# Kernel tuning notes

Measured on AMD Instinct MI355X. Metric: run time of the kernel, lower is better.

## Reference

```python
"""Hybrid bidirectional encoder trunk: DEPTH layers of parallel head-group token mixing
(differential attention | LongNet dilated sliding-window attention | 2-D neighbourhood attention)
followed by a gated conv-MLP, every sub-layer adaLN-modulated by a per-sequence vector c.

Inputs:  x (BATCH, SEQ, D_MODEL) float32, c (BATCH, D_MODEL) float32, plus per-layer parameters.
Output:  (BATCH, SEQ, D_MODEL) float32.
"""
import math
import jax, jax.numpy as jnp
from jax import lax
import numpy as np

D_MODEL = 1024
BATCH = 2
SEQ = 16384
DEPTH = 2

HEAD_DIM = 64
MIX_WIDTH = D_MODEL
N_HEADS_TOTAL = MIX_WIDTH // HEAD_DIM
N_HEADS_DIFF = N_HEADS_TOTAL // 4
N_HEADS_DIL = (N_HEADS_TOTAL - N_HEADS_DIFF) // 2
N_HEADS_NA = N_HEADS_TOTAL - N_HEADS_DIFF - N_HEADS_DIL
DIFF_QK_DIM = HEAD_DIM // 2
DIL_PATTERNS = ((128, 1), (512, 4), (2048, 16))
GRID_W = 64
NA_KH = 8
NA_KW = 16
D_FF = 2816
CONV_W = 3
ROPE_THETA = 10000.0
Q_BLOCK = 128
EPS = 1e-6
NEG = -1e30


def rms_norm(x, g):
    xf = x.astype(jnp.float32)
    y = xf * lax.rsqrt(jnp.mean(xf * xf, axis=-1, keepdims=True) + EPS)
    return y.astype(x.dtype) * g


def rope(x, pos):
    half = x.shape[-1] // 2
    inv = ROPE_THETA ** (-jnp.arange(half, dtype=jnp.float32) / half)
    ang = pos[..., None] * inv
    cos, sin = jnp.cos(ang), jnp.sin(ang)
    x1 = x[..., :half].astype(jnp.float32)
    x2 = x[..., half:].astype(jnp.float32)
    return jnp.concatenate([x1 * cos - x2 * sin, x2 * cos + x1 * sin], axis=-1).astype(x.dtype)


def diff_attention(q, k, v, diff_lambda, subln_g, layer_idx):
    B, H, S, _, DQK = q.shape
    DH = v.shape[-1]
    lam_init = 0.8 - 0.6 * math.exp(-0.3 * layer_idx)
    lq1, lk1, lq2, lk2 = diff_lambda[0], diff_lambda[1], diff_lambda[2], diff_lambda[3]
    lam = (jnp.exp(jnp.sum(lq1 * lk1).astype(jnp.float32))
           - jnp.exp(jnp.sum(lq2 * lk2).astype(jnp.float32)) + lam_init)
    scale = DQK ** -0.5
    n_blk = S // Q_BLOCK
    qb = q.reshape(B, H, n_blk, Q_BLOCK, 2, DQK).transpose(2, 0, 1, 3, 4, 5)

    def block(qi):
        s = jnp.einsum('bhqmd,bhkmd->bhmqk', qi, k).astype(jnp.float32) * scale
        p = jax.nn.softmax(s, axis=-1)
        a = p[:, :, 0] - lam * p[:, :, 1]
        return jnp.einsum('bhqk,bhkd->bhqd', a.astype(v.dtype), v)

    o = lax.map(block, qb)
    o = o.transpose(1, 2, 0, 3, 4).reshape(B, H, S, DH)
    return rms_norm(o, subln_g) * (1.0 - lam_init)


def banded_window_attention(q, k, v, r):
    lead = q.shape[:-2]
    L, DH = q.shape[-2:]
    n = -(-L // r)
    padl = [(0, 0)] * len(lead)
    qb = jnp.pad(q, padl + [(0, n * r - L), (0, 0)]).reshape(*lead, n, r, DH)

    def key_blocks(t):
        tp = jnp.pad(t, padl + [(r, (n + 1) * r - L), (0, 0)]).reshape(*lead, n + 2, r, DH)
        return jnp.concatenate([tp[..., :-2, :, :], tp[..., 1:-1, :, :], tp[..., 2:, :, :]], axis=-2)

    kb, vb = key_blocks(k), key_blocks(v)
    qi = jnp.arange(r)[:, None]
    kj = jnp.arange(3 * r)[None, :]
    key_pos = jnp.arange(n)[:, None, None] * r - r + kj
    mask = (kj >= qi) & (kj <= qi + 2 * r) & (key_pos >= 0) & (key_pos < L)
    s = jnp.einsum('...nqd,...nkd->...nqk', qb, kb).astype(jnp.float32) * (DH ** -0.5)
    s = jnp.where(mask, s, NEG)
    m = jnp.max(s, axis=-1, keepdims=True)
    p = jnp.exp(s - m)
    den = jnp.sum(p, axis=-1)
    o = jnp.einsum('...nqk,...nkd->...nqd', (p / den[..., None]).astype(v.dtype), vb)
    lse = m[..., 0] + jnp.log(den)
    return o.reshape(*lead, n * r, DH)[..., :L, :], lse.reshape(*lead, n * r)[..., :L]


def dilated_attention(q, k, v):
    B, H, S, DH = q.shape
    outs, lses = [], []
    for window, dil in DIL_PATTERNS:
        r = window // (2 * dil)
        L = S // dil

        def split(t):
            return t.reshape(B, H, L, dil, DH).transpose(0, 1, 3, 2, 4)

        o, lse = banded_window_attention(split(q), split(k), split(v), r)
        outs.append(o.transpose(0, 1, 3, 2, 4).reshape(B, H, S, DH))
        lses.append(lse.transpose(0, 1, 3, 2).reshape(B, H, S))
    w = jax.nn.softmax(jnp.stack(lses, axis=0), axis=0)
    out = jnp.sum(w[..., None] * jnp.stack(outs, axis=0).astype(jnp.float32), axis=0)
    return out.astype(q.dtype)


def neighborhood_attention(q, k, v, rpb):
    B, H, S, DH = q.shape
    rows = S // GRID_W
    kh = min(NA_KH, rows)
    kw = NA_KW
    qg = q.reshape(B, H, rows, GRID_W, DH)
    kg = k.reshape(B, H, rows, GRID_W, DH)
    vg = v.reshape(B, H, rows, GRID_W, DH)
    r = jnp.arange(rows)
    row_start = jnp.clip(r - kh // 2, 0, rows - kh)
    key_rows = row_start[:, None] + jnp.arange(kh)[None, :]
    kr = kg[:, :, key_rows]
    vr = vg[:, :, key_rows]
    col = jnp.arange(GRID_W)
    col_start = jnp.clip(col - kw // 2, 0, GRID_W - kw)
    col_mask = (col[None, :] >= col_start[:, None]) & (col[None, :] < col_start[:, None] + kw)
    dr = key_rows - r[:, None] + (NA_KH - 1)
    dc = jnp.clip(col[None, :] - col[:, None], -(kw - 1), kw - 1) + (NA_KW - 1)
    bias = rpb[:, dr[:, None, :, None], dc[None, :, None, :]]
    s = jnp.einsum('bhrqd,bhrjkd->bhrqjk', qg, kr).astype(jnp.float32) * (DH ** -0.5)
    s = s + bias[None].astype(jnp.float32)
    s = jnp.where(col_mask[:, None, :], s, NEG)
    p = jax.nn.softmax(s.reshape(B, H, rows, GRID_W, kh * GRID_W), axis=-1)
    o = jnp.einsum('bhrqn,bhrnd->bhrqd', p.astype(v.dtype), vr.reshape(B, H, rows, kh * GRID_W, DH))
    return o.reshape(B, H, S, DH)


def hybrid_mixer(h, w_in, diff_lambda, diff_subln, na_rpb, w_out, layer_idx):
    B, S, _ = h.shape
    proj = h @ w_in
    wa, wb, wc = N_HEADS_DIFF * HEAD_DIM, N_HEADS_DIL * HEAD_DIM, N_HEADS_NA * HEAD_DIM
    offs = np.cumsum([wa, wa, wa, wb, wb, wb, wc, wc, wc])[:-1].tolist()
    qa, ka, va, qb, kb, vb, qc, kc, vc = jnp.split(proj, offs, axis=-1)
    pos = jnp.arange(S, dtype=jnp.float32)

    def heads(t, n_h):
        return t.reshape(B, S, n_h, HEAD_DIM).transpose(0, 2, 1, 3)

    def diff_heads(t):
        return t.reshape(B, S, N_HEADS_DIFF, 2, DIFF_QK_DIM).transpose(0, 2, 1, 3, 4)

    def merge(o):
        return o.transpose(0, 2, 1, 3).reshape(B, S, -1)

    o_a = diff_attention(rope(diff_heads(qa), pos[:, None]), rope(diff_heads(ka), pos[:, None]),
                         heads(va, N_HEADS_DIFF), diff_lambda, diff_subln, layer_idx)
    o_b = dilated_attention(rope(heads(qb, N_HEADS_DIL), pos), rope(heads(kb, N_HEADS_DIL), pos),
                            heads(vb, N_HEADS_DIL))
    o_c = neighborhood_attention(heads(qc, N_HEADS_NA), heads(kc, N_HEADS_NA), heads(vc, N_HEADS_NA), na_rpb)
    o = jnp.concatenate([merge(o_a), merge(o_b), merge(o_c)], axis=-1)
    return o @ w_out


def conv_glu_ffn(h, w_up, conv_w, conv_b, w_down):
    S = h.shape[1]
    g, u = jnp.split(h @ w_up, 2, axis=-1)
    pad = CONV_W // 2
    gp = jnp.pad(g, ((0, 0), (pad, pad), (0, 0)))
    gc = conv_b
    for j in range(CONV_W):
        gc = gc + gp[:, j:j + S] * conv_w[j]
    return (jax.nn.silu(gc) * u) @ w_down


def setup_inputs(seed: int = 0) -> dict:
    key = jax.random.key(seed)
    ks = jax.random.split(key, 16)
    D = D_MODEL

    def nrm(k, shape, s):
        return jax.random.normal(k, shape, jnp.float32) * s

    return {
        "x": nrm(ks[0], (BATCH, SEQ, D), 1.0),
        "c": nrm(ks[1], (BATCH, D), 1.0),
        "w_ada": nrm(ks[2], (DEPTH, D, 6 * D), 0.5 * D ** -0.5),
        "b_ada": nrm(ks[3], (DEPTH, 6 * D), 0.02),
        "g_attn": 1.0 + nrm(ks[4], (DEPTH, D), 0.02),
        "w_in": nrm(ks[5], (DEPTH, D, 3 * MIX_WIDTH), D ** -0.5),
        "diff_lambda": nrm(ks[6], (DEPTH, 4, DIFF_QK_DIM), 0.1),
        "diff_subln": 1.0 + nrm(ks[7], (DEPTH, HEAD_DIM), 0.02),
        "na_rpb": nrm(ks[8], (DEPTH, N_HEADS_NA, 2 * NA_KH - 1, 2 * NA_KW - 1), 0.1),
        "w_out": nrm(ks[9], (DEPTH, MIX_WIDTH, D), MIX_WIDTH ** -0.5),
        "g_ffn": 1.0 + nrm(ks[10], (DEPTH, D), 0.02),
        "w_up": nrm(ks[11], (DEPTH, D, 2 * D_FF), D ** -0.5),
        "conv_w": nrm(ks[12], (DEPTH, CONV_W, D_FF), CONV_W ** -0.5),
        "conv_b": nrm(ks[13], (DEPTH, D_FF), 0.02),
        "w_down": nrm(ks[14], (DEPTH, D_FF, D), D_FF ** -0.5),
        "g_final": 1.0 + nrm(ks[15], (D,), 0.02),
    }


def reference(x, c, w_ada, b_ada, g_attn, w_in, diff_lambda, diff_subln, na_rpb, w_out,
              g_ffn, w_up, conv_w, conv_b, w_down, g_final):
    for l in range(DEPTH):
        mod = jax.nn.silu(c) @ w_ada[l] + b_ada[l]
        sh_a, sc_a, gt_a, sh_f, sc_f, gt_f = [m[:, None, :] for m in jnp.split(mod, 6, axis=-1)]
        h = rms_norm(x, g_attn[l]) * (1.0 + sc_a) + sh_a
        x = x + gt_a * hybrid_mixer(h, w_in[l], diff_lambda[l], diff_subln[l], na_rpb[l], w_out[l], l)
        h = rms_norm(x, g_ffn[l]) * (1.0 + sc_f) + sh_f
        x = x + gt_f * conv_glu_ffn(h, w_up[l], conv_w[l], conv_b[l], w_down[l])
    return rms_norm(x, g_final)
```

## Files before the change

### kernel.hip

```cpp
#include <hip/hip_runtime.h>
#include <hip/hip_cooperative_groups.h>
#include <cstdio>
#include <cstring>
namespace cg = cooperative_groups;

#ifndef COOP
#define COOP 1
#endif

#define DI __device__ __forceinline__
#define LAS __attribute__((address_space(3)))
typedef unsigned short u16;
using bf16x8 = __attribute__((ext_vector_type(8))) short;
using s16x4  = __attribute__((ext_vector_type(4))) short;
using f32x16 = __attribute__((ext_vector_type(16))) float;
using f32x4  = __attribute__((ext_vector_type(4))) float;
typedef __bf16 bf2_t __attribute__((ext_vector_type(2)));
typedef float f2_t __attribute__((ext_vector_type(2)));
#define MFMA32(a, b, c) __builtin_amdgcn_mfma_f32_32x32x16_bf16((a), (b), (c), 0, 0, 0)

constexpr int S = 16384, NTOK = 32768, DFF = 2816, NPROJ = 3072;
constexpr int NTHR = 512, NWAVE = 8;
constexpr float LOG2E = 1.4426950408889634f;
constexpr float QSCALE_DIFF = 0.25503486164919736f;
constexpr float QSCALE_64   = 0.18033688011112042f;
constexpr float NEGBIG = -1e30f;
constexpr int LDS_BYTES = 131072;

__device__ const float ROPE_INV16[16] = {
1.000000000e+00f, 5.623413324e-01f, 3.162277639e-01f, 1.778279394e-01f, 1.000000015e-01f, 5.623413250e-02f, 3.162277490e-02f, 1.778279431e-02f, 9.999999776e-03f, 5.623413250e-03f, 3.162277630e-03f, 1.778279431e-03f, 1.000000047e-03f, 5.623413017e-04f, 3.162277571e-04f, 1.778279402e-04f};
__device__ const float ROPE_INV32[32] = {
1.000000000e+00f, 7.498942018e-01f, 5.623413324e-01f, 4.216965139e-01f, 3.162277639e-01f, 2.371373773e-01f, 1.778279394e-01f, 1.333521456e-01f, 1.000000015e-01f, 7.498942316e-02f, 5.623413250e-02f, 4.216964915e-02f, 3.162277490e-02f, 2.371373773e-02f, 1.778279431e-02f, 1.333521400e-02f, 9.999999776e-03f, 7.498942316e-03f, 5.623413250e-03f, 4.216964822e-03f, 3.162277630e-03f, 2.371373819e-03f, 1.778279431e-03f, 1.333521446e-03f, 1.000000047e-03f, 7.498941850e-04f, 5.623413017e-04f, 4.216965172e-04f, 3.162277571e-04f, 2.371373703e-04f, 1.778279402e-04f, 1.333521504e-04f};

struct Params {
  const float *x, *c, *w_ada, *b_ada, *g_attn, *w_in, *diff_lambda, *diff_subln, *na_rpb, *w_out, *g_ffn, *w_up, *conv_w, *conv_b, *w_down, *g_final;
  float* out;
  u16 *wt_in, *wt_out, *wt_up, *wt_down;
  float* mod;
  unsigned* kmax;
  unsigned* bar;
  u16 *h, *o, *proj, *act;
  float lam_init[2];
  int ph_lo, ph_hi;
};

typedef const __attribute__((address_space(4))) Params& KP;
DI const __attribute__((address_space(4))) Params* kp_fresh() {
  const __attribute__((address_space(4))) Params* q = (const __attribute__((address_space(4))) Params*)__builtin_amdgcn_kernarg_segment_ptr();
  asm volatile("" : "+s"(q));
  return q;
}
DI unsigned pack2(float a, float b) { f2_t v = {a, b}; return __builtin_bit_cast(unsigned, __builtin_convertvector(v, bf2_t)); }
DI float bf2f(u16 v) { return __uint_as_float(((unsigned)v) << 16); }
DI float bflo(unsigned v) { return __uint_as_float(v << 16); }
DI float bfhi(unsigned v) { return __uint_as_float(v & 0xffff0000u); }
DI int crow(int i, int hh) { return (i & 3) + 8 * (i >> 2) + 4 * hh; }
DI float exp2_hw(float x) { return __builtin_amdgcn_exp2f(x); }
DI int otid() { int t = threadIdx.x; asm volatile("" : "+v"(t)); return t; }


#define XB_TMO      128
#define XB_XCNT(j)  (256  + 64 * (j))
#define XB_XSUB(j)  (1280 + 64 * (j))
#define XB_XGEN(j)  (2304 + 64 * (j))
#define XB_TOP      3328
#define XB_TOPGEN   3392
#define XCD_BAR_WORDS 3456
#define XB_SPIN_CAP (1u << 21)
DI unsigned xb_ld(unsigned* p)              { return __hip_atomic_load(p, __ATOMIC_RELAXED, __HIP_MEMORY_SCOPE_AGENT); }
DI unsigned xb_add(unsigned* p, unsigned v) { return __hip_atomic_fetch_add(p, v, __ATOMIC_RELAXED, __HIP_MEMORY_SCOPE_AGENT); }
DI unsigned xb_xcc_id() { return (unsigned)__builtin_amdgcn_s_getreg((3 << 11) | 20) & 0xFu; }
#define XB_SPIN(cond, bar) do { unsigned _sp = 0; while (cond) { __builtin_amdgcn_s_sleep(1); \
    if ((++_sp & 255u) == 0u) { if (xb_ld(&(bar)[XB_TMO])) break; if (_sp > XB_SPIN_CAP) { atomicAdd(&(bar)[XB_TMO], 1u); break; } } } } while (0)
struct XcdBarrier { unsigned* bar; unsigned x; volatile LAS unsigned* st; };
// ... 371 lines not shown
#pragma unroll
          for (int e = 0; e < 4; ++e) g[m][e] = ok ? acc[ai][0][m][n][e] : 0.f;
        }
#pragma unroll
        for (int m = 0; m < 4; ++m) {
          const int q = 16 * m + fr, tok = tokb + q;
          f32x4 r;
#pragma unroll
          for (int e = 0; e < 4; ++e) {
            const float srcm = (fr == 15 && m > 0) ? g[m > 0 ? m - 1 : 0][e] : g[m][e];
            const float srcp = (fr == 0 && m < 3) ? g[m < 3 ? m + 1 : 3][e] : g[m][e];
            const float gm = dpp_ror1(srcm), gp = dpp_ror15(srcp);
            const float cv = bb[e] + w0[e] * gm + w1[e] * g[m][e] + w2[e] * gp;
            r[e] = cv * __builtin_amdgcn_rcpf(1.f + exp2_hw(-LOG2E * cv)) * acc[ai][1][m][n][e];
          }
          if (q >= 1 && q <= 62 && tok < S)
            *(uint2*)(act + (size_t)(b * S + tok) * DFF + col) = make_uint2(pack2(r[0], r[1]), pack2(r[2], r[3]));
        }
      }
    }
  }
};

constexpr int VROW = 96;
constexpr int VT_WAVE = 64 * VROW;
DI bf16x8 v_frag_tr(const u16* Vb, int kb0, int mb, int sp, int lane) {
  const int i16 = lane & 15, q = i16 >> 2, pp = i16 & 3, blk = (lane >> 4) & 1, hh = lane >> 5;
  const u16* a0 = Vb + (kb0 + 16 * sp + 4 * hh + q) * VROW + (mb * 2 + blk) * 16 + 4 * pp;
  const s16x4 lo = __builtin_amdgcn_ds_read_tr16_b64_v4i16((LAS s16x4*)a0);
  const s16x4 hi = __builtin_amdgcn_ds_read_tr16_b64_v4i16((LAS s16x4*)(a0 + 8 * VROW));
  return __builtin_shufflevector(lo, hi, 0, 1, 2, 3, 4, 5, 6, 7);
}

template <int MODE>
DI void local_attn_item(KP p, int layer, int item, u16* sm) {
  const int tid = otid(), lane = tid & 63, w = __builtin_amdgcn_readfirstlane(tid >> 6), r = lane & 31, hh = lane >> 5;
  u16* Vw = sm + w * VT_WAVE;
  const int unit = item * NWAVE + w;
  const int b = unit / (6 * 512), rem = unit % (6 * 512), head = rem / 512, u = rem % 512;
  const u16* prow = p.proj + (size_t)b * S * NPROJ;
  int tq, qcol, kcol, vcol, niter, ocol;
  int t0 = 0, rr = 0, half = 0, row_start = 0;
  if (MODE == 0) {
    const int res = u & 15, chunk = u >> 4;
    t0 = res + 512 * chunk; tq = t0 + 16 * r;
    qcol = 768 + head * 64; kcol = 1152 + head * 64; vcol = 1536 + head * 64; niter = 17; ocol = 256 + head * 64;
  } else {
    rr = u >> 1; half = u & 1; tq = rr * 64 + half * 32 + r;
    row_start = rr - 4; row_start = row_start < 0 ? 0 : (row_start > 248 ? 248 : row_start);
    qcol = 1920 + head * 64; kcol = 2304 + head * 64; vcol = 2688 + head * 64; niter = 8; ocol = 640 + head * 64;
  }
  const float* rpb = p.na_rpb + ((size_t)layer * 6 + head) * 15 * 31;
  bf16x8 qf[4];
#pragma unroll
  for (int s = 0; s < 4; ++s) qf[s] = *(const bf16x8*)(prow + (size_t)tq * NPROJ + qcol + s * 16 + 8 * hh);

  auto geom = [&](int kbi, int& kbase, int& kstride, int& lim) __attribute__((always_inline)) {
    if (MODE == 0) {
      if (kbi < 20) { kstride = 1; kbase = t0 - 64 + kbi * 32; lim = 64; }
      else if (kbi < 28) { kstride = 4; kbase = t0 - 256 + 4 * (kbi - 20) * 32; lim = 256; }
      else if (kbi < 33) { kstride = 16; kbase = t0 - 1024 + 16 * (kbi - 28) * 32; lim = 1024; }
      else { kstride = 1; kbase = t0; lim = -1; }
    } else {
      kstride = 1; kbase = (row_start + (kbi >> 1)) * 64 + (kbi & 1) * 32; lim = 0;
    }
  };
  bf16x8 kfa[4], kfb[4];
  auto load_k = [&](int kbi, bf16x8 (&kf)[4]) __attribute__((always_inline)) {
    int kbase, kstride, lim; geom(kbi, kbase, kstride, lim);
    int kt = kbase + kstride * r; kt = kt < 0 ? 0 : (kt > S - 1 ? S - 1 : kt);
#pragma unroll
    for (int s = 0; s < 4; ++s) kf[s] = *(const bf16x8*)(prow + (size_t)kt * NPROJ + kcol + s * 16 + 8 * hh);
  };
  auto load_v1 = [&](int kbi, int i) __attribute__((always_inline)) -> uint4 {
    int kbase, kstride, lim; geom(kbi, kbase, kstride, lim);
    const int id = lane + i * 64, key = id >> 3, ch = id & 7;
    int vt = kbase + kstride * key; vt = vt < 0 ? 0 : (vt > S - 1 ? S - 1 : vt);
    return *(const uint4*)(prow + (size_t)vt * NPROJ + vcol + ch * 8);
  };
  f32x16 O[2];
#pragma unroll
  for (int mb = 0; mb < 2; ++mb)
#pragma unroll
    for (int i = 0; i < 16; ++i) O[mb][i] = 0.f;
  float m_run = NEGBIG, l_run = 0.f;
  load_k(0, kfa); load_k(1, kfb);
  for (int it = 0; it < niter; ++it) {
    uint4 va0, va1, va2, va3, vb0, vb1, vb2, vb3;
    if (MODE == 0) {
      va0 = load_v1(2 * it, 0); va1 = load_v1(2 * it, 1); va2 = load_v1(2 * it, 2); va3 = load_v1(2 * it, 3);
      vb0 = load_v1(2 * it + 1, 0); vb1 = load_v1(2 * it + 1, 1); vb2 = load_v1(2 * it + 1, 2); vb3 = load_v1(2 * it + 1, 3);
    }
    f32x16 Sc[2];
#pragma unroll
    for (int i = 0; i < 16; ++i) { Sc[0][i] = 0.f; Sc[1][i] = 0.f; }
#pragma unroll
    for (int s = 0; s < 4; ++s) { Sc[0] = MFMA32(kfa[s], qf[s], Sc[0]); Sc[1] = MFMA32(kfb[s], qf[s], Sc[1]); }
    int kbase0, kstride0, lim0, kbase1, kstride1, lim1;
    geom(2 * it, kbase0, kstride0, lim0); geom(2 * it + 1, kbase1, kstride1, lim1);
    float sv[2][16]; float tmax = NEGBIG;
#pragma unroll
    for (int h2 = 0; h2 < 2; ++h2)
#pragma unroll
      for (int i = 0; i < 16; ++i) {
        const int kk = crow(i, hh);
        const int kt = (h2 ? kbase1 : kbase0) + (h2 ? kstride1 : kstride0) * kk;
        bool valid; float sc = Sc[h2][i];
        if (MODE == 0) {
          int dq = kt - tq; dq = dq < 0 ? -dq : dq;
          valid = ((unsigned)kt < (unsigned)S) && (dq <= (h2 ? lim1 : lim0));
        } else {
          const int kc = kt & 63, krow = kt >> 6, qc = half * 32 + r;
          int cs = qc - 8; cs = cs < 0 ? 0 : (cs > 48 ? 48 : cs);
          valid = (kc >= cs) && (kc < cs + 16);
          int dc = kc - qc; dc = dc < -15 ? -15 : (dc > 15 ? 15 : dc);
          const float* rowp = rpb + (row_start + it - rr + 7) * 31 + 15;
          (void)krow;
          sc += rowp[dc] * LOG2E;
        }
        sv[h2][i] = valid ? sc : NEGBIG; tmax = fmaxf(tmax, sv[h2][i]);
        if (MODE == 1 && i == 15) __builtin_amdgcn_sched_barrier(0);
      }
    tmax = fmaxf(tmax, __shfl_xor(tmax, 32));
    const float m_new = fmaxf(m_run, tmax);
    if (__builtin_amdgcn_ballot_w64(m_new > m_run) != 0ull) {
      const float alpha = exp2_hw(m_run - m_new);
      m_run = m_new; l_run *= alpha;
#pragma unroll
      for (int mb = 0; mb < 2; ++mb)
#pragma unroll
        for (int i = 0; i < 16; ++i) O[mb][i] *= alpha;
    }
    bf16x8 pk[2][2];
#pragma unroll
    for (int h2 = 0; h2 < 2; ++h2)
#pragma unroll
      for (int sp = 0; sp < 2; ++sp) {
        unsigned q4[4];
#pragma unroll
        for (int q = 0; q < 4; ++q) {
          const float s0 = sv[h2][8 * sp + 2 * q], s1 = sv[h2][8 * sp + 2 * q + 1];
          const float p0 = (s0 > -1e29f) ? exp2_hw(s0 - m_run) : 0.f, p1 = (s1 > -1e29f) ? exp2_hw(s1 - m_run) : 0.f;
          l_run += p0; l_run += p1;
          q4[q] = pack2(p0, p1);
        }
        pk[h2][sp] = __builtin_bit_cast(bf16x8, make_uint4(q4[0], q4[1], q4[2], q4[3]));
      }
    __builtin_amdgcn_sched_barrier(0);
    if (MODE == 1) {
      va0 = load_v1(2 * it, 0); va1 = load_v1(2 * it, 1); va2 = load_v1(2 * it, 2); va3 = load_v1(2 * it, 3);
      vb0 = load_v1(2 * it + 1, 0); vb1 = load_v1(2 * it + 1, 1); vb2 = load_v1(2 * it + 1, 2); vb3 = load_v1(2 * it + 1, 3);
    }
    if (it + 1 < niter) { load_k(2 * it + 2, kfa); load_k(2 * it + 3, kfb); }
    {
      u16* vdst = Vw + (lane >> 3) * VROW + (lane & 7) * 8;
      *(uint4*)(vdst) = va0; *(uint4*)(vdst + 8 * VROW) = va1; *(uint4*)(vdst + 16 * VROW) = va2; *(uint4*)(vdst + 24 * VROW) = va3;
      *(uint4*)(vdst + 32 * VROW) = vb0; *(uint4*)(vdst + 40 * VROW) = vb1; *(uint4*)(vdst + 48 * VROW) = vb2; *(uint4*)(vdst + 56 * VROW) = vb3;
    }
#pragma unroll
    for (int h2 = 0; h2 < 2; ++h2)
#pragma unroll
      for (int sp = 0; sp < 2; ++sp)
#pragma unroll
        for (int mb = 0; mb < 2; ++mb) {
          const bf16x8 vf = v_frag_tr(Vw, h2 * 32, mb, sp, lane);
          O[mb] = MFMA32(vf, pk[h2][sp], O[mb]);
        }
  }
  const float l = l_run + __shfl_xor(l_run, 32);
  const float il = 1.f / l;
  u16* op = p.o + (size_t)(b * S + tq) * 1024 + ocol;
#pragma unroll
  for (int mb = 0; mb < 2; ++mb)
#pragma unroll
    for (int g = 0; g < 4; ++g) {
      const int d = mb * 32 + 8 * g + 4 * hh;
      *(uint2*)(op + d) = make_uint2(pack2(O[mb][4 * g] * il, O[mb][4 * g + 1] * il), pack2(O[mb][4 * g + 2] * il, O[mb][4 * g + 3] * il));
    }
}

DI void kmax_item(KP p, int layer, int kidx) {
  const int tid = otid(); const int gid = kidx * NTHR + tid;
  const int row = gid >> 2, head = gid & 3, b = row >> 14;
  const uint4* kp = (const uint4*)(p.proj + (size_t)row * NPROJ + 256 + head * 64);
  float n0 = 0.f, n1 = 0.f;
#pragma unroll
  for (int c = 0; c < 8; ++c) {
    const uint4 v = kp[c];
    const unsigned e[4] = {v.x, v.y, v.z, v.w};
    float s = 0.f;
#pragma unroll
    for (int q = 0; q < 4; ++q) { const float a = bflo(e[q]), bq = bfhi(e[q]); s += a * a + bq * bq; }
    if (c >= 4) n1 += s; else n0 += s;
  }
#pragma unroll
  for (int o = 4; o <= 32; o <<= 1) { n0 = fmaxf(n0, __shfl_xor(n0, o)); n1 = fmaxf(n1, __shfl_xor(n1, o)); }
  if ((tid & 63) < 4) {
    unsigned* km = p.kmax + layer * 16 + (b * 4 + head) * 2;
    atomicMax(km, __float_as_uint(n0)); atomicMax(km + 1, __float_as_uint(n1));
  }
}

DI void phase_local(KP p, int layer, u16* sm) {
  constexpr int N_DIL = 768, N_NA = 768, N_KM = 256;
  for (int it = blockIdx.x; it < N_DIL + N_NA + N_KM; it += gridDim.x) {
    if (it < N_DIL) local_attn_item<0>(p, layer, it, sm);
    else if (it < N_DIL + N_NA) local_attn_item<1>(p, layer, it - N_DIL, sm);
    else kmax_item(p, layer, it - N_DIL - N_NA);
  }
}

constexpr int KS_STRIDE = 72;
constexpr int KS_BUF = 64 * KS_STRIDE, VS_BUF = 64 * VROW;
DI void phase_diff(KP p, int layer, u16* sm) {
  const int tid = otid(), lane = tid & 63, w = __builtin_amdgcn_readfirstlane(tid >> 6), r = lane & 31, hh = lane >> 5;
  u16* Ks = sm; u16* Vs = sm + 2 * KS_BUF;
  float lam;
  {
    const float* dl = p.diff_lambda + layer * 128;
    float a = 0.f, c2 = 0.f;
    if (lane < 32) { a = dl[lane] * dl[32 + lane]; c2 = dl[64 + lane] * dl[96 + lane]; }
    a = wave_sum(a); c2 = wave_sum(c2);
    lam = __expf(a) - __expf(c2) + p.lam_init[layer];
  }
  const float lam_init = p.lam_init[layer];
  const float* sg = p.diff_subln + layer * 64;
  for (int it = blockIdx.x; it < 512; it += gridDim.x) {
    const int bh = it >> 6, qb = it & 63, b = bh >> 2, head = bh & 3;
    const u16* prow = p.proj + (size_t)b * S * NPROJ;
    const int tq = qb * 256 + w * 32 + r;
    bf16x8 qf[2][2];
    float qn[2];
#pragma unroll
    for (int m = 0; m < 2; ++m) {
      qn[m] = 0.f;
#pragma unroll
      for (int s = 0; s < 2; ++s) {
        qf[m][s] = *(const bf16x8*)(prow + (size_t)tq * NPROJ + head * 64 + m * 32 + s * 16 + 8 * hh);
#pragma unroll
        for (int j = 0; j < 8; ++j) { const float v = bf2f((u16)qf[m][s][j]); qn[m] += v * v; }
      }
      qn[m] += __shfl_xor(qn[m], 32);
    }
    float mbnd[2];
#pragma unroll
    for (int m = 0; m < 2; ++m) {
      const float km = __uint_as_float(p.kmax[layer * 16 + bh * 2 + m]);
      mbnd[m] = fmaxf(sqrtf(qn[m] * km) - 100.f, 0.f);
    }
    const bool noshift = __builtin_amdgcn_ballot_w64(mbnd[0] == 0.f && mbnd[1] == 0.f) == ~0ull;
    f32x16 O[2][2];
#pragma unroll
    for (int m = 0; m < 2; ++m)
#pragma unroll
      for (int mb = 0; mb < 2; ++mb)
#pragma unroll
        for (int i = 0; i < 16; ++i) O[m][mb][i] = 0.f;
    float lsum[2] = {0.f, 0.f};
    uint4 kr, vr;
    const int key0 = tid >> 3, ch = tid & 7;
    const u16* kg = prow + (size_t)key0 * NPROJ + 256 + head * 64 + ch * 8;
    auto gload = [&](int kt) __attribute__((always_inline)) {
      const u16* src = kg + (size_t)(kt * 64) * NPROJ;
      kr = *(const uint4*)src; vr = *(const uint4*)(src + 256);
    };
    auto lstore = [&](int buf) __attribute__((always_inline)) {
      *(uint4*)(Ks + buf * KS_BUF + key0 * KS_STRIDE + ch * 8) = kr;
      *(uint4*)(Vs + buf * VS_BUF + key0 * VROW + ch * 8) = vr;
    };
    gload(0); lstore(0);
    __syncthreads();
    if (noshift) {
    for (int kt = 0; kt < 256; ++kt) {
      const int buf = kt & 1;
      if (kt + 1 < 256) gload(kt + 1);
#pragma unroll
      for (int sub = 0; sub < 2; ++sub) {
#pragma unroll
        for (int m = 0; m < 2; ++m) {
          f32x16 Sc;
#pragma unroll
          for (int i = 0; i < 16; ++i) Sc[i] = 0.f;
#pragma unroll
          for (int s = 0; s < 2; ++s) {
            const bf16x8 kf = *(const bf16x8*)(Ks + buf * KS_BUF + (sub * 32 + r) * KS_STRIDE + m * 32 + s * 16 + 8 * hh);
            Sc = MFMA32(kf, qf[m][s], Sc);
          }
          bf16x8 pk[2];
#pragma unroll
          for (int sp = 0; sp < 2; ++sp) {
            unsigned q4[4];
#pragma unroll
            for (int q = 0; q < 4; ++q) {
              const float p0 = exp2_hw(Sc[8 * sp + 2 * q]), p1 = exp2_hw(Sc[8 * sp + 2 * q + 1]);
              lsum[m] += p0; lsum[m] += p1;
              q4[q] = pack2(p0, p1);
            }
            pk[sp] = __builtin_bit_cast(bf16x8, make_uint4(q4[0], q4[1], q4[2], q4[3]));
          }
#pragma unroll
          for (int sp = 0; sp < 2; ++sp)
#pragma unroll
            for (int mb = 0; mb < 2; ++mb) {
              const bf16x8 vf = v_frag_tr(Vs + buf * VS_BUF, sub * 32, mb, sp, lane);
              O[m][mb] = MFMA32(vf, pk[sp], O[m][mb]);
            }
        }
        __builtin_amdgcn_sched_barrier(0);
      }
      if (kt + 1 < 256) lstore(buf ^ 1);
      __syncthreads();
    }
    } else {
    for (int kt = 0; kt < 256; ++kt) {
      const int buf = kt & 1;
      if (kt + 1 < 256) gload(kt + 1);
#pragma unroll
      for (int sub = 0; sub < 2; ++sub) {
#pragma unroll
        for (int m = 0; m < 2; ++m) {
          f32x16 Sc;
#pragma unroll
          for (int i = 0; i < 16; ++i) Sc[i] = 0.f;
#pragma unroll
          for (int s = 0; s < 2; ++s) {
            const bf16x8 kf = *(const bf16x8*)(Ks + buf * KS_BUF + (sub * 32 + r) * KS_STRIDE + m * 32 + s * 16 + 8 * hh);
            Sc = MFMA32(kf, qf[m][s], Sc);
          }
          bf16x8 pk[2];
#pragma unroll
          for (int sp = 0; sp < 2; ++sp) {
            unsigned q4[4];
#pragma unroll
            for (int q = 0; q < 4; ++q) {
              const float p0 = exp2_hw(Sc[8 * sp + 2 * q] - mbnd[m]), p1 = exp2_hw(Sc[8 * sp + 2 * q + 1] - mbnd[m]);
              lsum[m] += p0; lsum[m] += p1;
              q4[q] = pack2(p0, p1);
            }
            pk[sp] = __builtin_bit_cast(bf16x8, make_uint4(q4[0], q4[1], q4[2], q4[3]));
          }
#pragma unroll
          for (int sp = 0; sp < 2; ++sp)
#pragma unroll
            for (int mb = 0; mb < 2; ++mb) {
              const bf16x8 vf = v_frag_tr(Vs + buf * VS_BUF, sub * 32, mb, sp, lane);
              O[m][mb] = MFMA32(vf, pk[sp], O[m][mb]);
            }
        }
        __builtin_amdgcn_sched_barrier(0);
      }
      if (kt + 1 < 256) lstore(buf ^ 1);
      __syncthreads();
    }
    }
    const float l0 = lsum[0] + __shfl_xor(lsum[0], 32);
    const float l1 = lsum[1] + __shfl_xor(lsum[1], 32);
    const float i0 = 1.f / l0, i1 = lam / l1;
    float ss = 0.f;
#pragma unroll
    for (int mb = 0; mb < 2; ++mb)
#pragma unroll
      for (int i = 0; i < 16; ++i) { const float v = O[0][mb][i] * i0 - O[1][mb][i] * i1; O[0][mb][i] = v; ss += v * v; }
    ss += __shfl_xor(ss, 32);
    const float inv = rsqrtf(ss * (1.f / 64.f) + 1e-6f) * (1.f - lam_init);
    u16* op = p.o + (size_t)(b * S + tq) * 1024 + head * 64;
#pragma unroll
    for (int mb = 0; mb < 2; ++mb)
#pragma unroll
      for (int g = 0; g < 4; ++g) {
        const int d = mb * 32 + 8 * g + 4 * hh;
        const float4 g4 = *(const float4*)(sg + d);
        *(uint2*)(op + d) = make_uint2(pack2(O[0][mb][4 * g] * inv * g4.x, O[0][mb][4 * g + 1] * inv * g4.y),
                                       pack2(O[0][mb][4 * g + 2] * inv * g4.z, O[0][mb][4 * g + 3] * inv * g4.w));
      }
  }
}

DI void phase_proj(KP p, int layer, LAS unsigned char* lds) {
  pg8::StaticOrder so; so.init(128, 12, gridDim.x, blockIdx.x);
  EpiProj e; e.proj = p.proj;
  pg8::gemm_phase<pg8::AMapPlain>(lds, p.h, p.wt_in + (size_t)layer * 3072 * 1024, 1024, so, e);
}
DI void phase_resid(const u16* A, int K, const u16* Bt, const float* xold, float* xnew, const float* gate, LAS unsigned char* lds) {
  pg8::StaticOrder so; so.init(128, 4, gridDim.x, blockIdx.x);
// ... 49 lines not shown
    { KP q = *kp_fresh(); phase_resid(q.o, 1024, q.wt_out + (size_t)layer * 1024 * 1024, (layer == 0) ? q.x : q.out, q.out, q.mod + layer * 2 * 6144 + 2048, lds); } xcd_barrier(xb);
    { KP q = *kp_fresh(); phase_norm<0>(q.out, q.g_ffn + layer * 1024, q.mod + layer * 2 * 6144, 3072, 4096, q.h, nullptr); } xcd_barrier(xb);
    phase_up(*kp_fresh(), layer, lds); xcd_barrier(xb);
    { KP q = *kp_fresh(); phase_resid(q.act, DFF, q.wt_down + (size_t)layer * 1024 * DFF, q.out, q.out, q.mod + layer * 2 * 6144 + 5120, lds); } xcd_barrier(xb);
  }
  { KP q = *kp_fresh(); phase_norm<1>(q.out, q.g_final, nullptr, 0, 0, nullptr, q.out); }
#else
  { KP q = *kp_fresh(); for (int ph = q.ph_lo; ph < q.ph_hi; ++ph) run_phase(q, ph, smraw); }
#endif
}

extern "C" void kernel_launch(void* const* d_in, const int* in_sizes, int n_in, void* d_out, int out_size, void* d_ws, size_t ws_size, hipStream_t stream) {
  (void)in_sizes; (void)n_in; (void)out_size;
  Params p;
  memset(&p, 0, sizeof(p));
  p.x = (const float*)d_in[0]; p.c = (const float*)d_in[1]; p.w_ada = (const float*)d_in[2]; p.b_ada = (const float*)d_in[3];
  p.g_attn = (const float*)d_in[4]; p.w_in = (const float*)d_in[5]; p.diff_lambda = (const float*)d_in[6]; p.diff_subln = (const float*)d_in[7];
  p.na_rpb = (const float*)d_in[8]; p.w_out = (const float*)d_in[9]; p.g_ffn = (const float*)d_in[10]; p.w_up = (const float*)d_in[11];
  p.conv_w = (const float*)d_in[12]; p.conv_b = (const float*)d_in[13]; p.w_down = (const float*)d_in[14]; p.g_final = (const float*)d_in[15];
  p.out = (float*)d_out;
  char* ws = (char*)d_ws; size_t off = 0;
  auto take = [&](size_t bytes) { char* q = ws + off; off += (bytes + 255) & ~(size_t)255; return q; };
  p.wt_in = (u16*)take((size_t)2 * 3072 * 1024 * 2);
  p.wt_out = (u16*)take((size_t)2 * 1024 * 1024 * 2);
  p.wt_up = (u16*)take((size_t)2 * 5632 * 1024 * 2);
  p.wt_down = (u16*)take((size_t)2 * 1024 * 2816 * 2);
  p.mod = (float*)take((size_t)2 * 2 * 6144 * 4);
  p.kmax = (unsigned*)take(256);
  p.bar = (unsigned*)take((size_t)XCD_BAR_WORDS * 4);
  (void)take(4096);
  p.h = (u16*)take((size_t)NTOK * 1024 * 2);
  p.o = (u16*)take((size_t)NTOK * 1024 * 2);
  p.proj = (u16*)take((size_t)NTOK * NPROJ * 2);
  p.act = p.proj;
  if (off > ws_size) { fprintf(stderr, "workspace too small: need %zu have %zu\n", off, ws_size); return; }
  p.lam_init[0] = 0.2f; p.lam_init[1] = 0.35550906759096934f;
  static int grid_blocks = 0;
  if (!grid_blocks) {
    int dev = 0, cus = 0, per_cu = 0;
    (void)hipGetDevice(&dev);
    (void)hipDeviceGetAttribute(&cus, hipDeviceAttributeMultiprocessorCount, dev);
    (void)hipOccupancyMaxActiveBlocksPerMultiprocessor(&per_cu, mega_kernel, NTHR, 0);
    if (per_cu > 1) per_cu = 1;
    if (per_cu < 1) per_cu = 1;
    grid_blocks = cus * per_cu;
  }
#if COOP
  p.ph_lo = 0; p.ph_hi = N_PHASES;
  (void)hipMemsetAsync(p.bar, 0, (size_t)XCD_BAR_WORDS * 4, stream);
  void* args[] = {&p};
  hipError_t e = hipLaunchCooperativeKernel((void*)mega_kernel, dim3(grid_blocks), dim3(NTHR), args, 0, stream);
  if (e != hipSuccess) fprintf(stderr, "cooperative launch failed: %s (grid %d)\n", hipGetErrorString(e), grid_blocks);
#else
  for (int ph = 0; ph < N_PHASES; ++ph) {
    p.ph_lo = ph; p.ph_hi = ph + 1;
    hipLaunchKernelGGL(mega_kernel, dim3(grid_blocks), dim3(NTHR), 0, stream, p);
  }
#endif
}
```

Baseline: 5.006 ms.

## Restructure dilated and neighbourhood attention as block-cooperative LDS-tiled kernels with LSE combine

Dilated attention is split per pattern into separate block-level items. Each item stages shared K/V tiles in LDS with double buffering, writes a partial output plus log-sum-exp per pattern, and a combine pass at the start of the diff phase merges the three patterns. Neighbourhood attention likewise moves from per-wave private gathers to block-shared K/V row tiles, with the relative position bias cached in LDS. The diff-attention K/V prefetch is deepened to three tiles ahead. The aim is to cut redundant global gathers across waves, at the cost of extra workspace traffic for partial outputs and LSE values, plus an added combine pass.

Measured after the change: 4.995 ms. About the same (-0.2%).

```diff
diff --git a/kernel.hip b/kernel.hip
--- a/kernel.hip
+++ b/kernel.hip
@@ -39,7 +39,8 @@
   float* mod;
   unsigned* kmax;
   unsigned* bar;
-  u16 *h, *o, *proj, *act;
+  u16 *h, *o, *proj, *act, *odil;
+  float* lse;
   float lam_init[2];
   int ph_lo, ph_hi;
 };
@@ -477,144 +478,40 @@
   return __builtin_shufflevector(lo, hi, 0, 1, 2, 3, 4, 5, 6, 7);
 }
 
-template <int MODE>
-DI void local_attn_item(KP p, int layer, int item, u16* sm) {
-  const int tid = otid(), lane = tid & 63, w = __builtin_amdgcn_readfirstlane(tid >> 6), r = lane & 31, hh = lane >> 5;
-  u16* Vw = sm + w * VT_WAVE;
-  const int unit = item * NWAVE + w;
-  const int b = unit / (6 * 512), rem = unit % (6 * 512), head = rem / 512, u = rem % 512;
-  const u16* prow = p.proj + (size_t)b * S * NPROJ;
-  int tq, qcol, kcol, vcol, niter, ocol;
-  int t0 = 0, rr = 0, half = 0, row_start = 0;
-  if (MODE == 0) {
-    const int res = u & 15, chunk = u >> 4;
-    t0 = res + 512 * chunk; tq = t0 + 16 * r;
-    qcol = 768 + head * 64; kcol = 1152 + head * 64; vcol = 1536 + head * 64; niter = 17; ocol = 256 + head * 64;
-  } else {
-    rr = u >> 1; half = u & 1; tq = rr * 64 + half * 32 + r;
-    row_start = rr - 4; row_start = row_start < 0 ? 0 : (row_start > 248 ? 248 : row_start);
-    qcol = 1920 + head * 64; kcol = 2304 + head * 64; vcol = 2688 + head * 64; niter = 8; ocol = 640 + head * 64;
-  }
-  const float* rpb = p.na_rpb + ((size_t)layer * 6 + head) * 15 * 31;
-  bf16x8 qf[4];
-#pragma unroll
-  for (int s = 0; s < 4; ++s) qf[s] = *(const bf16x8*)(prow + (size_t)tq * NPROJ + qcol + s * 16 + 8 * hh);
-
-  auto geom = [&](int kbi, int& kbase, int& kstride, int& lim) __attribute__((always_inline)) {
-    if (MODE == 0) {
-      if (kbi < 20) { kstride = 1; kbase = t0 - 64 + kbi * 32; lim = 64; }
-      else if (kbi < 28) { kstride = 4; kbase = t0 - 256 + 4 * (kbi - 20) * 32; lim = 256; }
-      else if (kbi < 33) { kstride = 16; kbase = t0 - 1024 + 16 * (kbi - 28) * 32; lim = 1024; }
-      else { kstride = 1; kbase = t0; lim = -1; }
-    } else {
-      kstride = 1; kbase = (row_start + (kbi >> 1)) * 64 + (kbi & 1) * 32; lim = 0;
-    }
-  };
-  bf16x8 kfa[4], kfb[4];
-  auto load_k = [&](int kbi, bf16x8 (&kf)[4]) __attribute__((always_inline)) {
-    int kbase, kstride, lim; geom(kbi, kbase, kstride, lim);
-    int kt = kbase + kstride * r; kt = kt < 0 ? 0 : (kt > S - 1 ? S - 1 : kt);
-#pragma unroll
-    for (int s = 0; s < 4; ++s) kf[s] = *(const bf16x8*)(prow + (size_t)kt * NPROJ + kcol + s * 16 + 8 * hh);
-  };
-  auto load_v1 = [&](int kbi, int i) __attribute__((always_inline)) -> uint4 {
-    int kbase, kstride, lim; geom(kbi, kbase, kstride, lim);
-    const int id = lane + i * 64, key = id >> 3, ch = id & 7;
-    int vt = kbase + kstride * key; vt = vt < 0 ? 0 : (vt > S - 1 ? S - 1 : vt);
-    return *(const uint4*)(prow + (size_t)vt * NPROJ + vcol + ch * 8);
-  };
-  f32x16 O[2];
-#pragma unroll
-  for (int mb = 0; mb < 2; ++mb)
-#pragma unroll
-    for (int i = 0; i < 16; ++i) O[mb][i] = 0.f;
-  float m_run = NEGBIG, l_run = 0.f;
-  load_k(0, kfa); load_k(1, kfb);
-  for (int it = 0; it < niter; ++it) {
-    uint4 va0, va1, va2, va3, vb0, vb1, vb2, vb3;
-    if (MODE == 0) {
-      va0 = load_v1(2 * it, 0); va1 = load_v1(2 * it, 1); va2 = load_v1(2 * it, 2); va3 = load_v1(2 * it, 3);
-      vb0 = load_v1(2 * it + 1, 0); vb1 = load_v1(2 * it + 1, 1); vb2 = load_v1(2 * it + 1, 2); vb3 = load_v1(2 * it + 1, 3);
-    }
-    f32x16 Sc[2];
-#pragma unroll
-    for (int i = 0; i < 16; ++i) { Sc[0][i] = 0.f; Sc[1][i] = 0.f; }
-#pragma unroll
-    for (int s = 0; s < 4; ++s) { Sc[0] = MFMA32(kfa[s], qf[s], Sc[0]); Sc[1] = MFMA32(kfb[s], qf[s], Sc[1]); }
-    int kbase0, kstride0, lim0, kbase1, kstride1, lim1;
-    geom(2 * it, kbase0, kstride0, lim0); geom(2 * it + 1, kbase1, kstride1, lim1);
-    float sv[2][16]; float tmax = NEGBIG;
-#pragma unroll
-    for (int h2 = 0; h2 < 2; ++h2)
-#pragma unroll
-      for (int i = 0; i < 16; ++i) {
-        const int kk = crow(i, hh);
-        const int kt = (h2 ? kbase1 : kbase0) + (h2 ? kstride1 : kstride0) * kk;
-        bool valid; float sc = Sc[h2][i];
-        if (MODE == 0) {
-          int dq = kt - tq; dq = dq < 0 ? -dq : dq;
-          valid = ((unsigned)kt < (unsigned)S) && (dq <= (h2 ? lim1 : lim0));
-        } else {
-          const int kc = kt & 63, krow = kt >> 6, qc = half * 32 + r;
-          int cs = qc - 8; cs = cs < 0 ? 0 : (cs > 48 ? 48 : cs);
-          valid = (kc >= cs) && (kc < cs + 16);
-          int dc = kc - qc; dc = dc < -15 ? -15 : (dc > 15 ? 15 : dc);
-          const float* rowp = rpb + (row_start + it - rr + 7) * 31 + 15;
-          (void)krow;
-          sc += rowp[dc] * LOG2E;
-        }
-        sv[h2][i] = valid ? sc : NEGBIG; tmax = fmaxf(tmax, sv[h2][i]);
-        if (MODE == 1 && i == 15) __builtin_amdgcn_sched_barrier(0);
+DI void local_softmax_step(float (&sv)[2][16], float& m_run, float& l_run, f32x16 (&O)[2], bf16x8 (&pk)[2][2]) {
+  float tmax = NEGBIG;
+#pragma unroll
+  for (int h2 = 0; h2 < 2; ++h2)
+#pragma unroll
+    for (int i = 0; i < 16; ++i) tmax = fmaxf(tmax, sv[h2][i]);
+  tmax = fmaxf(tmax, __shfl_xor(tmax, 32));
+  const float m_new = fmaxf(m_run, tmax);
+  if (__builtin_amdgcn_ballot_w64(m_new > m_run) != 0ull) {
+    const float alpha = exp2_hw(m_run - m_new);
+    m_run = m_new; l_run *= alpha;
+#pragma unroll
+    for (int mb = 0; mb < 2; ++mb)
+#pragma unroll
+      for (int i = 0; i < 16; ++i) O[mb][i] *= alpha;
+  }
+#pragma unroll
+  for (int h2 = 0; h2 < 2; ++h2)
+#pragma unroll
+    for (int sp = 0; sp < 2; ++sp) {
+      unsigned q4[4];
+#pragma unroll
+      for (int q = 0; q < 4; ++q) {
+        const float s0 = sv[h2][8 * sp + 2 * q], s1 = sv[h2][8 * sp + 2 * q + 1];
+        const float p0 = (s0 > -1e29f) ? exp2_hw(s0 - m_run) : 0.f, p1 = (s1 > -1e29f) ? exp2_hw(s1 - m_run) : 0.f;
+        l_run += p0; l_run += p1;
+        q4[q] = pack2(p0, p1);
       }
-    tmax = fmaxf(tmax, __shfl_xor(tmax, 32));
-    const float m_new = fmaxf(m_run, tmax);
-    if (__builtin_amdgcn_ballot_w64(m_new > m_run) != 0ull) {
-      const float alpha = exp2_hw(m_run - m_new);
-      m_run = m_new; l_run *= alpha;
-#pragma unroll
-      for (int mb = 0; mb < 2; ++mb)
-#pragma unroll
-        for (int i = 0; i < 16; ++i) O[mb][i] *= alpha;
-    }
-    bf16x8 pk[2][2];
-#pragma unroll
-    for (int h2 = 0; h2 < 2; ++h2)
-#pragma unroll
-      for (int sp = 0; sp < 2; ++sp) {
-        unsigned q4[4];
-#pragma unroll
-        for (int q = 0; q < 4; ++q) {
-          const float s0 = sv[h2][8 * sp + 2 * q], s1 = sv[h2][8 * sp + 2 * q + 1];
-          const float p0 = (s0 > -1e29f) ? exp2_hw(s0 - m_run) : 0.f, p1 = (s1 > -1e29f) ? exp2_hw(s1 - m_run) : 0.f;
-          l_run += p0; l_run += p1;
-          q4[q] = pack2(p0, p1);
-        }
-        pk[h2][sp] = __builtin_bit_cast(bf16x8, make_uint4(q4[0], q4[1], q4[2], q4[3]));
-      }
-    __builtin_amdgcn_sched_barrier(0);
-    if (MODE == 1) {
-      va0 = load_v1(2 * it, 0); va1 = load_v1(2 * it, 1); va2 = load_v1(2 * it, 2); va3 = load_v1(2 * it, 3);
-      vb0 = load_v1(2 * it + 1, 0); vb1 = load_v1(2 * it + 1, 1); vb2 = load_v1(2 * it + 1, 2); vb3 = load_v1(2 * it + 1, 3);
-    }
-    if (it + 1 < niter) { load_k(2 * it + 2, kfa); load_k(2 * it + 3, kfb); }
-    {
-      u16* vdst = Vw + (lane >> 3) * VROW + (lane & 7) * 8;
-      *(uint4*)(vdst) = va0; *(uint4*)(vdst + 8 * VROW) = va1; *(uint4*)(vdst + 16 * VROW) = va2; *(uint4*)(vdst + 24 * VROW) = va3;
-      *(uint4*)(vdst + 32 * VROW) = vb0; *(uint4*)(vdst + 40 * VROW) = vb1; *(uint4*)(vdst + 48 * VROW) = vb2; *(uint4*)(vdst + 56 * VROW) = vb3;
-    }
-#pragma unroll
-    for (int h2 = 0; h2 < 2; ++h2)
-#pragma unroll
-      for (int sp = 0; sp < 2; ++sp)
-#pragma unroll
-        for (int mb = 0; mb < 2; ++mb) {
-          const bf16x8 vf = v_frag_tr(Vw, h2 * 32, mb, sp, lane);
-          O[mb] = MFMA32(vf, pk[h2][sp], O[mb]);
-        }
-  }
+      pk[h2][sp] = __builtin_bit_cast(bf16x8, make_uint4(q4[0], q4[1], q4[2], q4[3]));
+    }
+}
+DI void local_store_out(const f32x16 (&O)[2], float l_run, u16* op, int hh) {
   const float l = l_run + __shfl_xor(l_run, 32);
   const float il = 1.f / l;
-  u16* op = p.o + (size_t)(b * S + tq) * 1024 + ocol;
 #pragma unroll
   for (int mb = 0; mb < 2; ++mb)
 #pragma unroll
@@ -622,6 +519,197 @@
       const int d = mb * 32 + 8 * g + 4 * hh;
       *(uint2*)(op + d) = make_uint2(pack2(O[mb][4 * g] * il, O[mb][4 * g + 1] * il), pack2(O[mb][4 * g + 2] * il, O[mb][4 * g + 3] * il));
     }
+}
+
+constexpr int KS_STRIDE = 72;
+constexpr int KS_BUF = 64 * KS_STRIDE, VS_BUF = 64 * VROW;
+DI void swin_attn_item(KP p, int item, u16* sm) {
+  const int tid = otid(), lane = tid & 63, w = __builtin_amdgcn_readfirstlane(tid >> 6), r = lane & 31, hh = lane >> 5;
+  u16* Ks = sm; u16* Vs = sm + 2 * KS_BUF;
+  const int bhp = item >> 6, sub = item & 63;
+  const int pat = bhp % 3, bh = bhp / 3, head = bh % 6, b = bh / 6;
+  const int sh = 2 * pat, L = S >> sh;
+  const int cls = sub >> (6 - sh), pb = sub & ((64 >> sh) - 1);
+  const int P = pb * 256;
+  const int qp = P + 32 * w + r, tq = cls + (qp << sh);
+  const u16* prow = p.proj + (size_t)b * S * NPROJ;
+  bf16x8 qf[4];
+#pragma unroll
+  for (int s = 0; s < 4; ++s) qf[s] = *(const bf16x8*)(prow + (size_t)tq * NPROJ + 768 + head * 64 + s * 16 + 8 * hh);
+  f32x16 O[2];
+#pragma unroll
+  for (int mb = 0; mb < 2; ++mb)
+#pragma unroll
+    for (int i = 0; i < 16; ++i) O[mb][i] = 0.f;
+  float m_run = NEGBIG, l_run = 0.f;
+  uint4 kr, vr;
+  const int key0 = tid >> 3, ch = tid & 7;
+  const u16* kg = prow + 1152 + head * 64 + ch * 8;
+  auto gload = [&](int j) __attribute__((always_inline)) {
+    int kp = P - 64 + 64 * j + key0; kp = kp < 0 ? 0 : (kp > L - 1 ? L - 1 : kp);
+    const u16* src = kg + (size_t)(cls + (kp << sh)) * NPROJ;
+    kr = *(const uint4*)src; vr = *(const uint4*)(src + 384);
+  };
+  auto lstore = [&](int buf) __attribute__((always_inline)) {
+    *(uint4*)(Ks + buf * KS_BUF + key0 * KS_STRIDE + ch * 8) = kr;
+    *(uint4*)(Vs + buf * VS_BUF + key0 * VROW + ch * 8) = vr;
+  };
+  gload(0); lstore(0);
+  __syncthreads();
+  const int jlo = w >> 1;
+#pragma unroll 1
+  for (int j = 0; j < 6; ++j) {
+    const int buf = j & 1;
+    if (j + 1 < 6) gload(j + 1);
+    if (j >= jlo && j <= jlo + 2) {
+      f32x16 Sc[2];
+#pragma unroll
+      for (int i = 0; i < 16; ++i) { Sc[0][i] = 0.f; Sc[1][i] = 0.f; }
+#pragma unroll
+      for (int s = 0; s < 4; ++s)
+#pragma unroll
+        for (int h2 = 0; h2 < 2; ++h2) {
+          const bf16x8 kf = *(const bf16x8*)(Ks + buf * KS_BUF + (h2 * 32 + r) * KS_STRIDE + s * 16 + 8 * hh);
+          Sc[h2] = MFMA32(kf, qf[s], Sc[h2]);
+        }
+      const int dbase = (64 * j - 32 * w) + 4 * hh - r;
+      const int kbase = P - 64 + 64 * j + 4 * hh;
+      float sv[2][16];
+#pragma unroll
+      for (int h2 = 0; h2 < 2; ++h2)
+#pragma unroll
+        for (int i = 0; i < 16; ++i) {
+          const int c = h2 * 32 + (i & 3) + 8 * (i >> 2);
+          const bool valid = ((unsigned)(dbase + c) <= 128u) && ((unsigned)(kbase + c) < (unsigned)L);
+          sv[h2][i] = valid ? Sc[h2][i] : NEGBIG;
+        }
+      bf16x8 pk[2][2];
+      local_softmax_step(sv, m_run, l_run, O, pk);
+#pragma unroll
+      for (int h2 = 0; h2 < 2; ++h2)
+#pragma unroll
+        for (int sp = 0; sp < 2; ++sp)
+#pragma unroll
+          for (int mb = 0; mb < 2; ++mb) {
+            const bf16x8 vf = v_frag_tr(Vs + buf * VS_BUF, h2 * 32, mb, sp, lane);
+            O[mb] = MFMA32(vf, pk[h2][sp], O[mb]);
+          }
+    }
+    if (j + 1 < 6) lstore(buf ^ 1);
+    __syncthreads();
+  }
+  const size_t orow = (size_t)pat * NTOK + (size_t)b * S + tq;
+  const float l = l_run + __shfl_xor(l_run, 32);
+  if (hh == 0) p.lse[orow * 6 + head] = m_run + __log2f(l);
+  local_store_out(O, l_run, p.odil + orow * 384 + head * 64, hh);
+}
+
+DI void combine_dil(KP p) {
+  const int tid = otid();
+  for (int tc = blockIdx.x; tc < 256; tc += gridDim.x) {
+#pragma unroll 1
+    for (int idx = tid; idx < 128 * 48; idx += NTHR) {
+      const int tok = tc * 128 + idx / 48, c8 = idx % 48, head = c8 >> 3;
+      float ls[3], wgt[3];
+#pragma unroll
+      for (int q = 0; q < 3; ++q) ls[q] = p.lse[((size_t)q * NTOK + tok) * 6 + head];
+      const float mx = fmaxf(ls[0], fmaxf(ls[1], ls[2]));
+      float sum = 0.f;
+#pragma unroll
+      for (int q = 0; q < 3; ++q) { wgt[q] = exp2_hw(ls[q] - mx); sum += wgt[q]; }
+      const float isum = 1.f / sum;
+      float acc[8];
+#pragma unroll
+      for (int e = 0; e < 8; ++e) acc[e] = 0.f;
+#pragma unroll
+      for (int q = 0; q < 3; ++q) {
+        const uint4 v = *(const uint4*)(p.odil + ((size_t)q * NTOK + tok) * 384 + c8 * 8);
+        const float wq = wgt[q] * isum;
+        acc[0] += wq * bflo(v.x); acc[1] += wq * bfhi(v.x); acc[2] += wq * bflo(v.y); acc[3] += wq * bfhi(v.y);
+        acc[4] += wq * bflo(v.z); acc[5] += wq * bfhi(v.z); acc[6] += wq * bflo(v.w); acc[7] += wq * bfhi(v.w);
+      }
+      *(uint4*)(p.o + (size_t)tok * 1024 + 256 + c8 * 8) = make_uint4(pack2(acc[0], acc[1]), pack2(acc[2], acc[3]), pack2(acc[4], acc[5]), pack2(acc[6], acc[7]));
+    }
+  }
+}
+
+constexpr int RPB_PAD = 48, RPB_LDS = 15 * 31 + 2 * RPB_PAD;
+DI void na_attn_item(KP p, int layer, int item, u16* sm) {
+  const int tid = otid(), lane = tid & 63, w = __builtin_amdgcn_readfirstlane(tid >> 6), r = lane & 31, hh = lane >> 5;
+  u16* Ks = sm; u16* Vs = sm + 2 * KS_BUF;
+  const int b = item / (6 * 64), rem = item % (6 * 64), head = rem / 64, g = rem % 64;
+  const int rr = 4 * g + (w >> 1), half = w & 1;
+  const int tq = rr * 64 + half * 32 + r, qc = half * 32 + r;
+  auto rstart = [](int x) { int v = x - 4; return v < 0 ? 0 : (v > 248 ? 248 : v); };
+  const int my_rs = rstart(rr), rs_lo = rstart(4 * g), rs_hi = rstart(4 * g + 3) + 7;
+  const u16* prow = p.proj + (size_t)b * S * NPROJ;
+  const float* rpb = p.na_rpb + ((size_t)layer * 6 + head) * 15 * 31;
+  bf16x8 qf[4];
+#pragma unroll
+  for (int s = 0; s < 4; ++s) qf[s] = *(const bf16x8*)(prow + (size_t)tq * NPROJ + 1920 + head * 64 + s * 16 + 8 * hh);
+  int cs = qc - 8; cs = cs < 0 ? 0 : (cs > 48 ? 48 : cs);
+  float* rtab = (float*)(sm + 2 * KS_BUF + 2 * VS_BUF);
+  for (int i = tid; i < RPB_LDS; i += NTHR) { const int j = i - RPB_PAD; rtab[i] = (j >= 0 && j < 15 * 31) ? rpb[j] * LOG2E : 0.f; }
+  const int vbase = 4 * hh - cs;
+  f32x16 O[2];
+#pragma unroll
+  for (int mb = 0; mb < 2; ++mb)
+#pragma unroll
+    for (int i = 0; i < 16; ++i) O[mb][i] = 0.f;
+  float m_run = NEGBIG, l_run = 0.f;
+  uint4 kr, vr;
+  const int key0 = tid >> 3, ch = tid & 7;
+  const u16* kg = prow + (size_t)key0 * NPROJ + 2304 + head * 64 + ch * 8;
+  auto gload = [&](int krow) __attribute__((always_inline)) {
+    const u16* src = kg + (size_t)(krow * 64) * NPROJ;
+    kr = *(const uint4*)src; vr = *(const uint4*)(src + 384);
+  };
+  auto lstore = [&](int buf) __attribute__((always_inline)) {
+    *(uint4*)(Ks + buf * KS_BUF + key0 * KS_STRIDE + ch * 8) = kr;
+    *(uint4*)(Vs + buf * VS_BUF + key0 * VROW + ch * 8) = vr;
+  };
+  gload(rs_lo); lstore(0);
+  __syncthreads();
+  for (int krow = rs_lo; krow <= rs_hi; ++krow) {
+    const int buf = (krow - rs_lo) & 1;
+    if (krow + 1 <= rs_hi) gload(krow + 1);
+    if (krow >= my_rs && krow < my_rs + 8) {
+      f32x16 Sc[2];
+#pragma unroll
+      for (int i = 0; i < 16; ++i) { Sc[0][i] = 0.f; Sc[1][i] = 0.f; }
+#pragma unroll
+      for (int s = 0; s < 4; ++s)
+#pragma unroll
+        for (int h2 = 0; h2 < 2; ++h2) {
+          const bf16x8 kf = *(const bf16x8*)(Ks + buf * KS_BUF + (h2 * 32 + r) * KS_STRIDE + s * 16 + 8 * hh);
+          Sc[h2] = MFMA32(kf, qf[s], Sc[h2]);
+        }
+      const float* rowp = rtab + RPB_PAD + (krow - rr + 7) * 31 + 15 + 4 * hh - qc;
+      float sv[2][16];
+#pragma unroll
+      for (int h2 = 0; h2 < 2; ++h2)
+#pragma unroll
+        for (int i = 0; i < 16; ++i) {
+          const int c = h2 * 32 + (i & 3) + 8 * (i >> 2);
+          const bool valid = (unsigned)(vbase + c) < 16u;
+          sv[h2][i] = valid ? (Sc[h2][i] + rowp[c]) : NEGBIG;
+        }
+      bf16x8 pk[2][2];
+      local_softmax_step(sv, m_run, l_run, O, pk);
+#pragma unroll
+      for (int h2 = 0; h2 < 2; ++h2)
+#pragma unroll
+        for (int sp = 0; sp < 2; ++sp)
+#pragma unroll
+          for (int mb = 0; mb < 2; ++mb) {
+            const bf16x8 vf = v_frag_tr(Vs + buf * VS_BUF, h2 * 32, mb, sp, lane);
+            O[mb] = MFMA32(vf, pk[h2][sp], O[mb]);
+          }
+    }
+    if (krow + 1 <= rs_hi) lstore(buf ^ 1);
+    __syncthreads();
+  }
+  local_store_out(O, l_run, p.o + (size_t)(b * S + tq) * 1024 + 640 + head * 64, hh);
 }
 
 DI void kmax_item(KP p, int layer, int kidx) {
@@ -647,17 +735,17 @@
 }
 
 DI void phase_local(KP p, int layer, u16* sm) {
-  constexpr int N_DIL = 768, N_NA = 768, N_KM = 256;
+  constexpr int N_DIL = 2304, N_NA = 768, N_KM = 256;
   for (int it = blockIdx.x; it < N_DIL + N_NA + N_KM; it += gridDim.x) {
-    if (it < N_DIL) local_attn_item<0>(p, layer, it, sm);
-    else if (it < N_DIL + N_NA) local_attn_item<1>(p, layer, it - N_DIL, sm);
+    __syncthreads();
+    if (it < N_DIL) swin_attn_item(p, it, sm);
+    else if (it < N_DIL + N_NA) na_attn_item(p, layer, it - N_DIL, sm);
     else kmax_item(p, layer, it - N_DIL - N_NA);
   }
 }
 
-constexpr int KS_STRIDE = 72;
-constexpr int KS_BUF = 64 * KS_STRIDE, VS_BUF = 64 * VROW;
 DI void phase_diff(KP p, int layer, u16* sm) {
+  combine_dil(p);
   const int tid = otid(), lane = tid & 63, w = __builtin_amdgcn_readfirstlane(tid >> 6), r = lane & 31, hh = lane >> 5;
   u16* Ks = sm; u16* Vs = sm + 2 * KS_BUF;
   float lam;
@@ -702,23 +790,24 @@
 #pragma unroll
         for (int i = 0; i < 16; ++i) O[m][mb][i] = 0.f;
     float lsum[2] = {0.f, 0.f};
-    uint4 kr, vr;
+    uint4 kr, vr, kr2, vr2, kr3, vr3;
     const int key0 = tid >> 3, ch = tid & 7;
     const u16* kg = prow + (size_t)key0 * NPROJ + 256 + head * 64 + ch * 8;
-    auto gload = [&](int kt) __attribute__((always_inline)) {
-      const u16* src = kg + (size_t)(kt * 64) * NPROJ;
-      kr = *(const uint4*)src; vr = *(const uint4*)(src + 256);
+    auto gload = [&](int kt, uint4& kd, uint4& vd) __attribute__((always_inline)) {
+      const u16* src = kg + (size_t)((kt & 255) * 64) * NPROJ;
+      kd = *(const uint4*)src; vd = *(const uint4*)(src + 256);
     };
     auto lstore = [&](int buf) __attribute__((always_inline)) {
       *(uint4*)(Ks + buf * KS_BUF + key0 * KS_STRIDE + ch * 8) = kr;
       *(uint4*)(Vs + buf * VS_BUF + key0 * VROW + ch * 8) = vr;
     };
-    gload(0); lstore(0);
+    gload(0, kr, vr); lstore(0);
+    gload(1, kr, vr); gload(2, kr2, vr2);
     __syncthreads();
     if (noshift) {
     for (int kt = 0; kt < 256; ++kt) {
       const int buf = kt & 1;
-      if (kt + 1 < 256) gload(kt + 1);
+      gload(kt + 3, kr3, vr3);
 #pragma unroll
       for (int sub = 0; sub < 2; ++sub) {
 #pragma unroll
@@ -753,13 +842,14 @@
         }
         __builtin_amdgcn_sched_barrier(0);
       }
-      if (kt + 1 < 256) lstore(buf ^ 1);
+      lstore(buf ^ 1);
+      kr = kr2; vr = vr2; kr2 = kr3; vr2 = vr3;
       __syncthreads();
     }
     } else {
     for (int kt = 0; kt < 256; ++kt) {
       const int buf = kt & 1;
-      if (kt + 1 < 256) gload(kt + 1);
+      gload(kt + 3, kr3, vr3);
 #pragma unroll
       for (int sub = 0; sub < 2; ++sub) {
 #pragma unroll
@@ -794,7 +884,8 @@
         }
         __builtin_amdgcn_sched_barrier(0);
       }
-      if (kt + 1 < 256) lstore(buf ^ 1);
+      lstore(buf ^ 1);
+      kr = kr2; vr = vr2; kr2 = kr3; vr2 = vr3;
       __syncthreads();
     }
     }
@@ -910,6 +1001,8 @@
   p.h = (u16*)take((size_t)NTOK * 1024 * 2);
   p.o = (u16*)take((size_t)NTOK * 1024 * 2);
   p.proj = (u16*)take((size_t)NTOK * NPROJ * 2);
+  p.odil = (u16*)take((size_t)3 * NTOK * 384 * 2);
+  p.lse = (float*)take((size_t)3 * NTOK * 6 * 4);
   p.act = p.proj;
   if (off > ws_size) { fprintf(stderr, "workspace too small: need %zu have %zu\n", off, ws_size); return; }
   p.lam_init[0] = 0.2f; p.lam_init[1] = 0.35550906759096934f;
```
